# Kernel tuning notes

Measured on AMD Instinct MI355X. Metric: run time of the kernel, lower is better.

The kernel has to match this reference:

```python
"""Hybrid decoder layer (Hymba-style parallel head groups) with adaLN conditioning.

One layer:
  mod = SiLU(c) @ W_ada + b_ada -> (shift1, scale1, gate1, shift2, scale2, gate2)
  h   = RMSNorm(x) * (1 + scale1) + shift1
  u   = h @ W_in  (single combined projection; columns split among head groups)
    conv group (1024 ch):  y_conv = B * causal_depthwise_conv3(C * H)
    NSA group (8 heads x 128, 2 kv heads): compressed / selected / sliding-window
        branches, each with its own K/V columns, combined by sigmoid gates
  x   = x + gate1 * ([RMSNorm(y_conv) | RMSNorm(y_nsa)] @ W_out)
  h   = RMSNorm(x) * (1 + scale2) + shift2
  x   = x + gate2 * (relu(h @ W1)^2 @ W2)
Output: RMSNorm(x).
Inputs: x (BATCH, SEQ, D_MODEL), c (BATCH, D_MODEL), per-layer weights stacked on a
leading DEPTH axis. Output: (BATCH, SEQ, D_MODEL).
"""
import jax, jax.numpy as jnp
from jax import lax
import numpy as np

D_MODEL = 2048
BATCH = 4
SEQ = 8192
DEPTH = 1

D_MIX = D_MODEL
D_CONV = D_MIX // 2
CONV_WIDTH = 3
N_HEADS = 8
HEAD_DIM = 128
D_ATTN = N_HEADS * HEAD_DIM
N_KV_HEADS = 2
GQA_GROUP = N_HEADS // N_KV_HEADS
D_KV = N_KV_HEADS * HEAD_DIM
N_BRANCH = 3
CMP_LEN = 32
CMP_STRIDE = 16
CMP_HIDDEN = 256
SLC_LEN = 64
N_SLC = 16
WINDOW = 512
Q_BLOCK = 128
ROPE_THETA = 10000.0
D_FF = 4 * D_MODEL
EPS = 1e-6
FORCE_BONUS = 1e4
D_IN = 3 * D_CONV + D_ATTN + 2 * N_BRANCH * D_KV + N_BRANCH * N_HEADS


def rms_norm(x, g):
    xf = x.astype(jnp.float32)
    y = xf * lax.rsqrt(jnp.mean(xf * xf, axis=-1, keepdims=True) + EPS)
    return (y * g.astype(jnp.float32)).astype(x.dtype)


def modulate(h, shift, scale):
    return h * (1 + scale[:, None, :]) + shift[:, None, :]


def rope_tables(seq):
    inv = ROPE_THETA ** (-jnp.arange(0, HEAD_DIM, 2, dtype=jnp.float32) / HEAD_DIM)
    ang = jnp.arange(seq, dtype=jnp.float32)[:, None] * inv[None, :]
    return jnp.cos(ang), jnp.sin(ang)


def apply_rope(x, cos, sin):
    xf = x.astype(jnp.float32)
    x1, x2 = jnp.split(xf, 2, axis=-1)
    c = cos[:, None, :]
    s = sin[:, None, :]
    return jnp.concatenate([x1 * c - x2 * s, x2 * c + x1 * s], axis=-1).astype(x.dtype)


def masked_softmax(s, mask):
    s = jnp.where(mask, s, jnp.finfo(jnp.float32).min)
    p = jax.nn.softmax(s, axis=-1)
    return jnp.where(mask, p, 0.0)


def split_points():
    sizes = [D_CONV, D_CONV, D_CONV, D_ATTN] + [D_KV] * (2 * N_BRANCH) + [N_BRANCH * N_HEADS]
    return [int(v) for v in np.cumsum(sizes)[:-1]]


def short_conv_mixer(u_b, u_c, u_h, conv_w, conv_b):
    v = u_c * u_h
    S = v.shape[1]
    vp = jnp.pad(v, ((0, 0), (CONV_WIDTH - 1, 0), (0, 0)))
    z = conv_b + sum(conv_w[k] * vp[:, k:k + S] for k in range(CONV_WIDTH))
    return u_b * z


def compress(kv, pe, w1, w2):
    S = kv.shape[2]
    n_cmp = (S - CMP_LEN) // CMP_STRIDE + 1
    idx = jnp.arange(n_cmp)[:, None] * CMP_STRIDE + jnp.arange(CMP_LEN)[None, :]
    blocks = kv[:, :, idx, :] + pe
    flat = blocks.reshape(blocks.shape[:3] + (CMP_LEN * HEAD_DIM,))
    return jax.nn.gelu(flat @ w1) @ w2


def nsa_attention(q, k_cmp, v_cmp, k_slc, v_slc, k_win, v_win, gates):
    B, _, S, _ = q.shape
    n_cmp = k_cmp.shape[2]
    n_slc = S // SLC_LEN
    top = min(N_SLC, n_slc)
    n_qb = S // Q_BLOCK
    scale = HEAD_DIM ** -0.5
    cmp_end = jnp.arange(n_cmp) * CMP_STRIDE + CMP_LEN - 1
    ci = jnp.arange(n_cmp)[:, None]
    sj = jnp.arange(n_slc)[None, :]
    cmp_to_slc = ((ci * CMP_STRIDE <= sj * SLC_LEN + SLC_LEN - 1)
                  & (ci * CMP_STRIDE + CMP_LEN - 1 >= sj * SLC_LEN)).astype(jnp.float32)
    k_blocks = k_slc.reshape(B, N_KV_HEADS, n_slc, SLC_LEN, HEAD_DIM)
    v_blocks = v_slc.reshape(B, N_KV_HEADS, n_slc, SLC_LEN, HEAD_DIM)
    pad = ((0, 0), (0, 0), (WINDOW, 0), (0, 0))
    k_wp = jnp.pad(k_win, pad)
    v_wp = jnp.pad(v_win, pad)
    bi = jnp.arange(B)[:, None, None, None]
    gi = jnp.arange(N_KV_HEADS)[None, :, None, None]
    blk_ids = jnp.arange(n_slc)[None, :]
    in_blk = jnp.arange(SLC_LEN)

    def one_block(qb):
        qs = qb * Q_BLOCK
        t = qs + jnp.arange(Q_BLOCK)
        qbk = lax.dynamic_slice_in_dim(q, qs, Q_BLOCK, axis=2).reshape(
            B, N_KV_HEADS, GQA_GROUP, Q_BLOCK, HEAD_DIM)
        s = jnp.einsum('bgrqd,bgnd->bgrqn', qbk, k_cmp).astype(jnp.float32) * scale
        p_cmp = masked_softmax(s, cmp_end[None, :] <= t[:, None])
        o_cmp = jnp.einsum('bgrqn,bgnd->bgrqd', p_cmp.astype(v_cmp.dtype), v_cmp)
        imp = jnp.einsum('bgrqn,nj->bgqj', p_cmp, cmp_to_slc)
        cur = (t // SLC_LEN)[:, None]
        valid = blk_ids * SLC_LEN <= t[:, None]
        forced = (blk_ids == 0) | (blk_ids == cur) | (blk_ids == cur - 1)
        score = jnp.where(valid, imp + jnp.where(forced, FORCE_BONUS, 0.0), -1.0)
        _, sel = lax.top_k(score, top)
        k_sel = k_blocks[bi, gi, sel].reshape(B, N_KV_HEADS, Q_BLOCK, top * SLC_LEN, HEAD_DIM)
        v_sel = v_blocks[bi, gi, sel].reshape(B, N_KV_HEADS, Q_BLOCK, top * SLC_LEN, HEAD_DIM)
        pos = (sel[..., None] * SLC_LEN + in_blk).reshape(B, N_KV_HEADS, Q_BLOCK, top * SLC_LEN)
        s = jnp.einsum('bgrqd,bgqkd->bgrqk', qbk, k_sel).astype(jnp.float32) * scale
        p = masked_softmax(s, (pos <= t[:, None])[:, :, None])
        o_slc = jnp.einsum('bgrqk,bgqkd->bgrqd', p.astype(v_sel.dtype), v_sel)
        kw = lax.dynamic_slice_in_dim(k_wp, qs, WINDOW + Q_BLOCK, axis=2)
        vw = lax.dynamic_slice_in_dim(v_wp, qs, WINDOW + Q_BLOCK, axis=2)
        kpos = (qs - WINDOW + jnp.arange(WINDOW + Q_BLOCK))[None, :]
        wmask = (kpos >= 0) & (kpos <= t[:, None]) & (kpos > t[:, None] - WINDOW)
        s = jnp.einsum('bgrqd,bgkd->bgrqk', qbk, kw).astype(jnp.float32) * scale
        p = masked_softmax(s, wmask)
        o_win = jnp.einsum('bgrqk,bgkd->bgrqd', p.astype(vw.dtype), vw)
        g = lax.dynamic_slice_in_dim(gates, qs, Q_BLOCK, axis=1).reshape(
            B, Q_BLOCK, N_KV_HEADS, GQA_GROUP, N_BRANCH).transpose(0, 2, 3, 1, 4)
        return g[..., 0:1] * o_cmp + g[..., 1:2] * o_slc + g[..., 2:3] * o_win

    out = lax.map(one_block, jnp.arange(n_qb))
    return out.transpose(1, 0, 4, 2, 3, 5).reshape(B, S, D_ATTN)


def setup_inputs(seed: int = 0) -> dict:
    key = jax.random.key(seed)
    ks = jax.random.split(key, 24)
    f32 = jnp.float32

    def nrm(k, shape, s):
        return jax.random.normal(k, shape, f32) * s

    L = DEPTH
    return {
        "x": nrm(ks[0], (BATCH, SEQ, D_MODEL), 1.0),
        "c": nrm(ks[1], (BATCH, D_MODEL), 1.0),
        "w_ada": nrm(ks[2], (L, D_MODEL, 6 * D_MODEL), 0.5 * D_MODEL ** -0.5),
        "b_ada": nrm(ks[3], (L, 6 * D_MODEL), 0.02),
        "norm1_g": 1.0 + nrm(ks[4], (L, D_MODEL), 0.02),
        "w_in": nrm(ks[5], (L, D_MODEL, D_IN), D_MODEL ** -0.5),
        "conv_w": nrm(ks[6], (L, CONV_WIDTH, D_CONV), CONV_WIDTH ** -0.5),
        "conv_b": nrm(ks[7], (L, D_CONV), 0.02),
        "cmp_pe_k": nrm(ks[8], (L, CMP_LEN, HEAD_DIM), 0.1),
        "cmp_pe_v": nrm(ks[9], (L, CMP_LEN, HEAD_DIM), 0.1),
        "cmp_w1_k": nrm(ks[10], (L, CMP_LEN * HEAD_DIM, CMP_HIDDEN), (CMP_LEN * HEAD_DIM) ** -0.5),
        "cmp_w2_k": nrm(ks[11], (L, CMP_HIDDEN, HEAD_DIM), CMP_HIDDEN ** -0.5),
        "cmp_w1_v": nrm(ks[12], (L, CMP_LEN * HEAD_DIM, CMP_HIDDEN), (CMP_LEN * HEAD_DIM) ** -0.5),
        "cmp_w2_v": nrm(ks[13], (L, CMP_HIDDEN, HEAD_DIM), CMP_HIDDEN ** -0.5),
        "gnorm_conv_g": 1.0 + nrm(ks[14], (L, D_CONV), 0.02),
        "gnorm_attn_g": 1.0 + nrm(ks[15], (L, D_ATTN), 0.02),
        "w_out": nrm(ks[16], (L, D_MIX, D_MODEL), D_MIX ** -0.5),
        "norm2_g": 1.0 + nrm(ks[17], (L, D_MODEL), 0.02),
        "w_ff1": nrm(ks[18], (L, D_MODEL, D_FF), D_MODEL ** -0.5),
        "w_ff2": nrm(ks[19], (L, D_FF, D_MODEL), D_FF ** -0.5),
        "normf_g": 1.0 + nrm(ks[20], (D_MODEL,), 0.02),
    }


def reference(x, c, w_ada, b_ada, norm1_g, w_in, conv_w, conv_b, cmp_pe_k, cmp_pe_v,
              cmp_w1_k, cmp_w2_k, cmp_w1_v, cmp_w2_v, gnorm_conv_g, gnorm_attn_g,
              w_out, norm2_g, w_ff1, w_ff2, normf_g):
    B, S, _ = x.shape
    cos, sin = rope_tables(S)
    mod_all = jnp.einsum('bd,ldm->lbm', jax.nn.silu(c), w_ada) + b_ada[:, None, :]
    cuts = split_points()

    def kv_heads(t, rope):
        t = t.reshape(B, S, N_KV_HEADS, HEAD_DIM)
        if rope:
            t = apply_rope(t, cos, sin)
        return t.transpose(0, 2, 1, 3)

    for l in range(DEPTH):
        sh1, sc1, g1, sh2, sc2, g2 = jnp.split(mod_all[l], 6, axis=-1)
        h = modulate(rms_norm(x, norm1_g[l]), sh1, sc1)
        u = h @ w_in[l]
        u_b, u_c, u_h, q, kc, vc, ksl, vsl, kwn, vwn, gl = jnp.split(u, cuts, axis=-1)
        y_conv = short_conv_mixer(u_b, u_c, u_h, conv_w[l], conv_b[l])
        q = apply_rope(q.reshape(B, S, N_HEADS, HEAD_DIM), cos, sin).transpose(0, 2, 1, 3)
        k_cmp = compress(kv_heads(kc, True), cmp_pe_k[l], cmp_w1_k[l], cmp_w2_k[l])
        v_cmp = compress(kv_heads(vc, False), cmp_pe_v[l], cmp_w1_v[l], cmp_w2_v[l])
        gates = jax.nn.sigmoid(gl.astype(jnp.float32)).astype(x.dtype).reshape(
            B, S, N_HEADS, N_BRANCH)
        y_attn = nsa_attention(q, k_cmp, v_cmp, kv_heads(ksl, True), kv_heads(vsl, False),
                               kv_heads(kwn, True), kv_heads(vwn, False), gates)
        mixed = jnp.concatenate([rms_norm(y_conv, gnorm_conv_g[l]),
                                 rms_norm(y_attn, gnorm_attn_g[l])], axis=-1)
        x = x + g1[:, None, :] * (mixed @ w_out[l])
        h = modulate(rms_norm(x, norm2_g[l]), sh2, sc2)
        x = x + g2[:, None, :] * (jnp.square(jax.nn.relu(h @ w_ff1[l])) @ w_ff2[l])
    return rms_norm(x, normf_g)
```

## Files before the change

kernel.hip:

```cpp
#include <hip/hip_runtime.h>
#include <hip/hip_cooperative_groups.h>
#include <cstdint>
#include <cstdio>
namespace cg = cooperative_groups;


#define LAS __attribute__((address_space(3)))
typedef _Float16 h16;
typedef _Float16 half8 __attribute__((ext_vector_type(8)));
typedef _Float16 half4 __attribute__((ext_vector_type(4)));
typedef _Float16 half2v __attribute__((ext_vector_type(2)));
typedef float f32x4 __attribute__((ext_vector_type(4)));
typedef float f32x2 __attribute__((ext_vector_type(2)));
typedef unsigned u32x4 __attribute__((ext_vector_type(4)));
typedef unsigned u32x2 __attribute__((ext_vector_type(2)));

constexpr int NB = 4, SEQ = 8192, NT = NB * SEQ, DM = 2048, DIN = 5656, DINP = 5888, DFF = 8192;
constexpr int OFF_UB = 0, OFF_UC = 1024, OFF_UH = 2048, OFF_Q = 3072, OFF_KC = 4096, OFF_VC = 4352, OFF_KS = 4608, OFF_VS = 4864,
              OFF_KW = 5120, OFF_VW = 5376, OFF_GL = 5632;
constexpr float EPS = 1e-6f;
constexpr int NTHR = 512;
constexpr int LDS_BYTES = 136 * 1024;

constexpr size_t WS_BAR   = 0;
// ... 261 lines not shown
    LAS float* scr = (LAS float*)lds;
    unsigned char* ws = P.ws;
    for (int it = bid; it < P0_ITEMS; it += G) {
        if (it < P0_ADA) {
            LAS float* sc = scr;
            LAS float* red = scr + 8192;
            const float* c = P.in[1];
            for (int i = tid; i < 8192; i += NTHR) { const float v = c[i]; sc[i] = v / (1.f + __expf(-v)); }
            __syncthreads();
            const int cl = tid & 15, kg = tid >> 4;
            f32x4 a0 = {0, 0, 0, 0}, a1 = a0, a2 = a0, a3 = a0;
            const float* W = P.in[2] + 64 * it + 4 * cl;
#pragma unroll 8
            for (int k = kg; k < 2048; k += 32) { const f32x4 w = *(const f32x4*)(W + (size_t)k * 12288);
                a0 += sc[k] * w; a1 += sc[2048 + k] * w; a2 += sc[4096 + k] * w; a3 += sc[6144 + k] * w; }
#pragma unroll
            for (int j = 0; j < 4; ++j) { red[(kg * 4 + 0) * 64 + 4 * cl + j] = a0[j]; red[(kg * 4 + 1) * 64 + 4 * cl + j] = a1[j];
                red[(kg * 4 + 2) * 64 + 4 * cl + j] = a2[j]; red[(kg * 4 + 3) * 64 + 4 * cl + j] = a3[j]; }
            __syncthreads();
            if (tid < 256) { const int b = tid >> 6, col = tid & 63; float s = 0.f;
                for (int q = 0; q < 32; ++q) s += red[(q * 4 + b) * 64 + col];
                ((float*)(ws + WS_MOD))[b * 12288 + 64 * it + col] = s + P.in[3][64 * it + col]; }
            __syncthreads();
        } else if (it < P0_OFF_TWIN) {
            const int q = it - P0_OFF_B1, kv = q >> 5, part = q & 31;
            const float* pe = P.in[8 + kv]; const float* W1 = P.in[kv ? 12 : 10];
            const int col = tid & 255, kh = tid >> 8; float s = 0.f;
            for (int k = 128 * part + 64 * kh; k < 128 * part + 64 * kh + 64; ++k) s += pe[k] * W1[(size_t)k * 256 + col];
            scr[tid] = s; __syncthreads();
            if (tid < 256) ((float*)(ws + WS_B1P))[(kv * 32 + part) * 256 + tid] = scr[tid] + scr[tid + 256];
            __syncthreads();
        } else if (it < P0_OFF_TWOUT) transpose_tile(P.in[5], DM, DIN, DINP, (h16*)(ws + WS_WIN), it - P0_OFF_TWIN, scr, tid);
        else if (it < P0_OFF_TW1)     transpose_tile(P.in[16], DM, DM, DM, (h16*)(ws + WS_WOUT), it - P0_OFF_TWOUT, scr, tid, true);
        else if (it < P0_OFF_TW2)     transpose_tile(P.in[18], DM, DFF, DFF, (h16*)(ws + WS_W1), it - P0_OFF_TW1, scr, tid, true);
        else if (it < P0_OFF_TC1K)    transpose_tile(P.in[19], DFF, DM, DM, (h16*)(ws + WS_W2), it - P0_OFF_TW2, scr, tid, true);
        else if (it < P0_OFF_TC1V)    transpose_tile(P.in[10], 4096, 256, 256, (h16*)(ws + WS_CW1K), it - P0_OFF_TC1K, scr, tid);
        else if (it < P0_OFF_TC2K)    transpose_tile(P.in[12], 4096, 256, 256, (h16*)(ws + WS_CW1V), it - P0_OFF_TC1V, scr, tid);
        else if (it < P0_OFF_TC2V)    transpose_tile(P.in[11], 256, 128, 128, (h16*)(ws + WS_CW2K), it - P0_OFF_TC2K, scr, tid);
        else                          transpose_tile(P.in[13], 256, 128, 128, (h16*)(ws + WS_CW2V), it - P0_OFF_TC2V, scr, tid);
    }
}

template <bool BF, bool IN_F16> __device__ __forceinline__ void norm_mod_rows(const void* __restrict__ Xv, const float* __restrict__ gw, const float* __restrict__ mod, int sh_off, int sc_off,
                                              h16* __restrict__ H, int G, int bid) {
    const int lane = threadIdx.x & 63, wave = threadIdx.x >> 6;
    for (int r = bid * 8 + wave; r < NT; r += G * 8) {
        const int b = r >> 13; f32x4 v[8]; float ss = 0.f;
        if (IN_F16) { const h16* xr = (const h16*)Xv + (size_t)r * DM;
#pragma unroll
            for (int i = 0; i < 8; ++i) { const half4 hv = *(const half4*)(xr + 4 * (lane + 64 * i)); v[i] = (f32x4){(float)hv[0], (float)hv[1], (float)hv[2], (float)hv[3]}; } }
        else { const float* xr = (const float*)Xv + (size_t)r * DM;
#pragma unroll
            for (int i = 0; i < 8; ++i) v[i] = *(const f32x4*)(xr + 4 * (lane + 64 * i)); }
#pragma unroll
        for (int i = 0; i < 8; ++i) ss += v[i][0] * v[i][0] + v[i][1] * v[i][1] + v[i][2] * v[i][2] + v[i][3] * v[i][3];
        ss = wave_sum(ss); const float rstd = rsqrtf(ss * (1.f / DM) + EPS);
        const float* mb = mod + (size_t)b * 12288;
#pragma unroll
        for (int i = 0; i < 8; ++i) { const int c = 4 * (lane + 64 * i);
            const f32x4 g = *(const f32x4*)(gw + c), sh = *(const f32x4*)(mb + sh_off + c), sc = *(const f32x4*)(mb + sc_off + c);
            const f32x4 o = (v[i] * rstd) * g * (1.f + sc) + sh;
            u32x2 w; w.x = pg8::pk2<BF>(o[0], o[1]); w.y = pg8::pk2<BF>(o[2], o[3]);
            *(u32x2*)(H + (size_t)r * DM + c) = w; }
    }
}
__device__ __forceinline__ void final_norm_rows(const h16* __restrict__ X, float* __restrict__ O, const float* __restrict__ gw, int G, int bid) {
    const int lane = threadIdx.x & 63, wave = threadIdx.x >> 6;
    for (int r = bid * 8 + wave; r < NT; r += G * 8) {
        const h16* xr = X + (size_t)r * DM; f32x4 v[8]; float ss = 0.f;
#pragma unroll
        for (int i = 0; i < 8; ++i) { const half4 hv = *(const half4*)(xr + 4 * (lane + 64 * i)); v[i] = (f32x4){(float)hv[0], (float)hv[1], (float)hv[2], (float)hv[3]};
            ss += v[i][0] * v[i][0] + v[i][1] * v[i][1] + v[i][2] * v[i][2] + v[i][3] * v[i][3]; }
        ss = wave_sum(ss); const float rstd = rsqrtf(ss * (1.f / DM) + EPS);
#pragma unroll
        for (int i = 0; i < 8; ++i) { const int c = 4 * (lane + 64 * i); const f32x4 g = *(const f32x4*)(gw + c); *(f32x4*)(O + (size_t)r * DM + c) = (v[i] * rstd) * g; }
    }
}

__device__ __forceinline__ void post_u_rows(const Ptrs& P, int G, int bid) {
    const int lane = threadIdx.x & 63, wave = threadIdx.x >> 6;
    h16* U = (h16*)(P.ws + WS_U); h16* MIX = (h16*)(P.ws + WS_H);
    const float* cw = P.in[6]; const float* cb = P.in[7]; const float* gcv = P.in[14];
    const int hsel = lane >> 3, c8 = lane & 7;
    float inv[8];
#pragma unroll
    for (int e = 0; e < 8; ++e) inv[e] = (float)exp2(-(double)(8 * c8 + e) * (13.287712379549449 / 64.0));
    float wcb[16], wc0[16], wc1[16], wc2[16], wg[16];
#pragma unroll
    for (int hf = 0; hf < 2; ++hf)
#pragma unroll
        for (int j = 0; j < 8; ++j) { const int ch = 512 * hf + 8 * lane + j; wcb[8 * hf + j] = cb[ch]; wc0[8 * hf + j] = cw[ch]; wc1[8 * hf + j] = cw[1024 + ch]; wc2[8 * hf + j] = cw[2048 + ch]; wg[8 * hf + j] = gcv[ch]; }
    for (int r = bid * 8 + wave; r < NT; r += G * 8) {
        const int pos = r & (SEQ - 1); h16* u = U + (size_t)r * DINP;
        float cs[8], sn[8];
#pragma unroll
        for (int e = 0; e < 8; ++e) { const float ang = (float)pos * inv[e];
            double rev = (double)ang * 0.15915494309189535; rev -= __builtin_rint(rev);
            const float rf = (float)rev; cs[e] = __builtin_amdgcn_cosf(rf); sn[e] = __builtin_amdgcn_sinf(rf); }
#pragma unroll
        for (int rd = 0; rd < 2; ++rd) {
            const int base = rd == 0 ? OFF_Q + 128 * hsel : (hsel < 2 ? OFF_KC + 128 * hsel : (hsel < 4 ? OFF_KS + 128 * (hsel - 2) : OFF_KW + 128 * (hsel - 4)));
            if (rd == 0 || hsel < 6) {
                const half8 x1 = *(const half8*)(u + base + 8 * c8), x2 = *(const half8*)(u + base + 64 + 8 * c8); half8 o1, o2;
#pragma unroll
                for (int e = 0; e < 8; ++e) { const float a = (float)x1[e], bq = (float)x2[e]; o1[e] = (h16)(a * cs[e] - bq * sn[e]); o2[e] = (h16)(bq * cs[e] + a * sn[e]); }
                *(half8*)(u + base + 8 * c8) = o1; *(half8*)(u + base + 64 + 8 * c8) = o2; }
        }
        float y[16]; float ss = 0.f;
#pragma unroll
        for (int hf = 0; hf < 2; ++hf) {
            const int ch = 512 * hf + 8 * lane;
            const half8 ub = *(const half8*)(u + OFF_UB + ch), c0 = *(const half8*)(u + OFF_UC + ch), h0 = *(const half8*)(u + OFF_UH + ch);
            half8 c1 = c0 * (h16)0, h1 = c1, c2 = c1, h2 = c1;
            if (pos >= 1) { c1 = *(const half8*)(u - DINP + OFF_UC + ch); h1 = *(const half8*)(u - DINP + OFF_UH + ch); }
            if (pos >= 2) { c2 = *(const half8*)(u - 2 * DINP + OFF_UC + ch); h2 = *(const half8*)(u - 2 * DINP + OFF_UH + ch); }
#pragma unroll
            for (int j = 0; j < 8; ++j) {
                const float v0 = (float)c0[j] * (float)h0[j], v1 = (float)c1[j] * (float)h1[j], v2 = (float)c2[j] * (float)h2[j];
                const float z = wcb[8 * hf + j] + wc0[8 * hf + j] * v2 + wc1[8 * hf + j] * v1 + wc2[8 * hf + j] * v0;
                const float yy = (float)ub[j] * z; y[8 * hf + j] = yy; ss += yy * yy; }
        }
        ss = wave_sum(ss); const float rstd = rsqrtf(ss * (1.f / 1024.f) + EPS);
#pragma unroll
        for (int hf = 0; hf < 2; ++hf) { const int ch = 512 * hf + 8 * lane; float f[8];
#pragma unroll
            for (int j = 0; j < 8; ++j) f[j] = y[8 * hf + j] * rstd * wg[8 * hf + j];
            u32x4 o; o.x = pg8::pk_bf2(f[0], f[1]); o.y = pg8::pk_bf2(f[2], f[3]); o.z = pg8::pk_bf2(f[4], f[5]); o.w = pg8::pk_bf2(f[6], f[7]);
            *(u32x4*)(MIX + (size_t)r * DM + ch) = o; }
    }
}

__device__ __forceinline__ float gelu_tanh(float x) {
    const float z = 0.7978845608028654f * (x + 0.044715f * x * x * x);
    const float e = __expf(2.f * z);
    const float th = 1.f - 2.f / (e + 1.f);
    return 0.5f * x * (1.f + th);
}
__device__ __forceinline__ void compress_phase(const Ptrs& P, LAS unsigned char* lds, int G, int bid) {
    const int tid = threadIdx.x, lane = tid & 63, w = tid >> 6, fr = lane & 15, fq = lane >> 4;
    const h16* U = (const h16*)(P.ws + WS_U);
    LAS h16* hid = (LAS h16*)lds;
    for (int unit = bid; unit < 256; unit += G) {
        const int kv = unit >> 7, bg = (unit >> 4) & 7, nb = unit & 15, b = bg >> 1, g = bg & 1, n0 = nb * 32;
        const h16* W1t = (const h16*)(P.ws + (kv ? WS_CW1V : WS_CW1K));
        const h16* W2t = (const h16*)(P.ws + (kv ? WS_CW2V : WS_CW2K));
        const float* b1p = (const float*)(P.ws + WS_B1P) + kv * 32 * 256;
        h16* OUT = (h16*)(P.ws + (kv ? WS_VCMP : WS_KCMP)) + (size_t)bg * 512 * 128;
        const int coff = (kv ? OFF_VC : OFF_KC) + g * 128;
        f32x4 acc[2][2];
#pragma unroll
        for (int i = 0; i < 2; ++i)
#pragma unroll
            for (int j = 0; j < 2; ++j) acc[i][j] = (f32x4){0.f, 0.f, 0.f, 0.f};
        half8 fa[4][4][2], fb[2][4][2];
        const h16* arow[2];
#pragma unroll
        for (int mt = 0; mt < 2; ++mt) arow[mt] = U + (size_t)(b * SEQ + 16 * (n0 + 16 * mt + fr)) * DINP + coff + 8 * fq;
        const h16* brow[2];
#pragma unroll
        for (int nt = 0; nt < 2; ++nt) brow[nt] = W1t + (size_t)(32 * w + 16 * nt + fr) * 4096 + 8 * fq;
#define CP_LOADA(buf_, pos_) do { _Pragma("unroll") for (int mt = 0; mt < 2; ++mt) { const int t0 = 16 * (n0 + 16 * mt + fr); const int pc = (t0 + (pos_) < SEQ) ? (pos_) : (SEQ - 1 - t0); \
            _Pragma("unroll") for (int ks = 0; ks < 4; ++ks) fa[buf_][ks][mt] = *(const half8*)(arow[mt] + (size_t)pc * DINP + 32 * ks); } } while (0)
#define CP_LOADB(buf_, pos_) do { _Pragma("unroll") for (int ks = 0; ks < 4; ++ks) _Pragma("unroll") for (int nt = 0; nt < 2; ++nt) fb[buf_][ks][nt] = *(const half8*)(brow[nt] + (pos_) * 128 + 32 * ks); } while (0)
#define CP_MMA(ba_, bb_) do { _Pragma("unroll") for (int ks = 0; ks < 4; ++ks) _Pragma("unroll") for (int mt = 0; mt < 2; ++mt) _Pragma("unroll") for (int nt = 0; nt < 2; ++nt) \
            acc[mt][nt] = __builtin_amdgcn_mfma_f32_16x16x32_f16(fa[ba_][ks][mt], fb[bb_][ks][nt], acc[mt][nt], 0, 0, 0); } while (0)
        CP_LOADA(0, 0); CP_LOADB(0, 0); CP_LOADA(1, 1); CP_LOADA(2, 2);
#pragma unroll 1
        for (int pos = 0; pos < 32; pos += 4) {
            CP_LOADB(1, pos + 1); CP_LOADA(3, pos + 3); CP_MMA(0, 0);
            CP_LOADB(0, pos + 2); if (pos + 4 < 32) CP_LOADA(0, pos + 4); CP_MMA(1, 1);
            CP_LOADB(1, pos + 3); if (pos + 5 < 32) CP_LOADA(1, pos + 5); CP_MMA(2, 0);
            if (pos + 4 < 32) CP_LOADB(0, pos + 4); if (pos + 6 < 32) CP_LOADA(2, pos + 6); CP_MMA(3, 1);
        }
#undef CP_LOADA
#undef CP_LOADB
#undef CP_MMA
#pragma unroll
        for (int nt = 0; nt < 2; ++nt) { const int col = 32 * w + 16 * nt + fr; float bias = 0.f;
            { float bp[8];
#pragma unroll
              for (int q = 0; q < 8; ++q) bp[q] = b1p[(8 * fq + q) * 256 + col];
              bias = ((bp[0] + bp[1]) + (bp[2] + bp[3])) + ((bp[4] + bp[5]) + (bp[6] + bp[7]));
              bias += __shfl_xor(bias, 16); bias += __shfl_xor(bias, 32); }
#pragma unroll
            for (int mt = 0; mt < 2; ++mt)
#pragma unroll
                for (int j = 0; j < 4; ++j) hid[(16 * mt + 4 * fq + j) * 264 + col] = (h16)gelu_tanh(acc[mt][nt][j] + bias); }
        __syncthreads();
        f32x4 acc2[2]; acc2[0] = (f32x4){0.f, 0.f, 0.f, 0.f}; acc2[1] = acc2[0];
#pragma unroll
        for (int ks = 0; ks < 8; ++ks) {
            const half8 bb = *(const half8*)(W2t + (size_t)(16 * w + fr) * 256 + 32 * ks + 8 * fq);
#pragma unroll
            for (int mt = 0; mt < 2; ++mt) { const half8 a = *(const LAS half8*)(hid + (16 * mt + fr) * 264 + 32 * ks + 8 * fq);
                acc2[mt] = __builtin_amdgcn_mfma_f32_16x16x32_f16(a, bb, acc2[mt], 0, 0, 0); }
        }
#pragma unroll
        for (int mt = 0; mt < 2; ++mt)
#pragma unroll
            for (int j = 0; j < 4; ++j) OUT[(size_t)(n0 + 16 * mt + 4 * fq + j) * 128 + 16 * w + fr] = (h16)acc2[mt][j];
        __syncthreads();
    }
}

typedef short s16x4 __attribute__((ext_vector_type(4)));
typedef short s16x8 __attribute__((ext_vector_type(8)));
template <bool a0, bool a1> __device__ __forceinline__ void af_qk(const LAS unsigned char* kbuf, const unsigned (&kl)[4], const half8 (&qf)[2][4], f32x4 (&s)[2][4]) {
    const LAS unsigned char* ka[4];
    { int _ln; asm volatile("v_mov_b32 %0, %1" : "=v"(_ln) : "v"(kl[0]));
      const int fr_ = _ln & 15, e_ = (_ln >> 4) ^ fr_;
#pragma unroll
      for (int ks = 0; ks < 4; ++ks) ka[ks] = kbuf + fr_ * 256 + ((e_ ^ (4 * ks)) << 4); }
    half8 kf[2][4];
#pragma unroll
    for (int ks = 0; ks < 4; ++ks) kf[0][ks] = *(const LAS half8*)(ka[ks]);
#pragma unroll
    for (int kt = 0; kt < 4; ++kt) {
        if (kt < 3) {
#pragma unroll
            for (int ks = 0; ks < 4; ++ks) kf[(kt + 1) & 1][ks] = *(const LAS half8*)(ka[ks] + (kt + 1) * 4096); }
        s[0][kt] = (f32x4){0.f, 0.f, 0.f, 0.f}; s[1][kt] = (f32x4){0.f, 0.f, 0.f, 0.f};
#pragma unroll
        for (int ks = 0; ks < 4; ++ks) {
            if (a0) s[0][kt] = __builtin_amdgcn_mfma_f32_16x16x32_f16(kf[kt & 1][ks], qf[0][ks], s[0][kt], 0, 0, 0);
            if (a1) s[1][kt] = __builtin_amdgcn_mfma_f32_16x16x32_f16(kf[kt & 1][ks], qf[1][ks], s[1][kt], 0, 0, 0); }
        __builtin_amdgcn_sched_barrier(0);
    }
}
template <bool a0, bool a1> __device__ __forceinline__ void af_pv(const LAS unsigned char* vbuf, unsigned vl0, int z, const half8 (&pf)[2][2], f32x4 (&o)[2][8]) {
    const unsigned rb = (unsigned)(__UINTPTR_TYPE__)(vbuf + vl0);
    s16x4 vr[2][8];
#define AF_VLOAD(buf_, dt_) asm volatile("ds_read_b64_tr_b16 %0, %8\n\tds_read_b64_tr_b16 %1, %8 offset:4096\n\tds_read_b64_tr_b16 %2, %8 offset:8192\n\tds_read_b64_tr_b16 %3, %8 offset:12288\n\t" \
        "ds_read_b64_tr_b16 %4, %9\n\tds_read_b64_tr_b16 %5, %9 offset:4096\n\tds_read_b64_tr_b16 %6, %9 offset:8192\n\tds_read_b64_tr_b16 %7, %9 offset:12288" \
        : "=&v"(vr[buf_][0]), "=&v"(vr[buf_][1]), "=&v"(vr[buf_][2]), "=&v"(vr[buf_][3]), "=&v"(vr[buf_][4]), "=&v"(vr[buf_][5]), "=&v"(vr[buf_][6]), "=&v"(vr[buf_][7]) \
        : "v"(rb + ((unsigned)((dt_) ^ z) << 5)), "v"(rb + ((unsigned)(((dt_) + 1) ^ z) << 5)) : "memory")
#define AF_VWAIT(buf_, n_) asm volatile("s_waitcnt lgkmcnt(" #n_ ")" : "+v"(vr[buf_][0]), "+v"(vr[buf_][1]), "+v"(vr[buf_][2]), "+v"(vr[buf_][3]), "+v"(vr[buf_][4]), "+v"(vr[buf_][5]), "+v"(vr[buf_][6]), "+v"(vr[buf_][7]) :: "memory")
#define AF_VMMA(buf_, dt0_) do { _Pragma("unroll") for (int dd = 0; dd < 2; ++dd) _Pragma("unroll") for (int kp = 0; kp < 2; ++kp) { \
            const s16x4 lo = vr[buf_][4 * dd + 2 * kp], hi = vr[buf_][4 * dd + 2 * kp + 1]; \
            s16x8 v8; v8[0] = lo[0]; v8[1] = lo[1]; v8[2] = lo[2]; v8[3] = lo[3]; v8[4] = hi[0]; v8[5] = hi[1]; v8[6] = hi[2]; v8[7] = hi[3]; \
            const half8 vf = __builtin_bit_cast(half8, v8); \
            if (a0) o[0][(dt0_) + dd] = __builtin_amdgcn_mfma_f32_16x16x32_f16(vf, pf[0][kp], o[0][(dt0_) + dd], 0, 0, 0); \
            if (a1) o[1][(dt0_) + dd] = __builtin_amdgcn_mfma_f32_16x16x32_f16(vf, pf[1][kp], o[1][(dt0_) + dd], 0, 0, 0); } \
        __builtin_amdgcn_sched_barrier(0); } while (0)
    AF_VLOAD(0, 0); AF_VLOAD(1, 2);
    AF_VWAIT(0, 8); AF_VMMA(0, 0); AF_VLOAD(0, 4);
    AF_VWAIT(1, 8); AF_VMMA(1, 2); AF_VLOAD(1, 6);
    AF_VWAIT(0, 8); AF_VMMA(0, 4);
    AF_VWAIT(1, 0); AF_VMMA(1, 6);
#undef AF_VMMA
#undef AF_VLOAD
#undef AF_VWAIT
}
__device__ __forceinline__ void af_maskraw(f32x4 (&s)[4], int mbase, int mstep, int fq, int hi, int lo) {
#pragma unroll
    for (int kt = 0; kt < 4; ++kt)
#pragma unroll
        for (int jj = 0; jj < 4; ++jj) { const int met = mbase + mstep * (16 * kt + 4 * fq + jj); s[kt][jj] = (met <= hi && met > lo) ? s[kt][jj] : -3.0e38f; }
}
__device__ __forceinline__ float af_colmax(const f32x4 (&s)[4]) {
    float v = -1.0e30f;
#pragma unroll
    for (int kt = 0; kt < 4; ++kt) v = fmaxf(v, fmaxf(fmaxf(s[kt][0], s[kt][1]), fmaxf(s[kt][2], s[kt][3])));
    v = fmaxf(v, __shfl_xor(v, 16)); v = fmaxf(v, __shfl_xor(v, 32)); return v;
}
__device__ __forceinline__ void af_pack(const f32x4 (&s)[4], half8 (&pf)[2]) {
#pragma unroll
    for (int kp = 0; kp < 2; ++kp) { half8 h;
#pragma unroll
        for (int jj = 0; jj < 4; ++jj) { h[jj] = (h16)s[2 * kp][jj]; h[4 + jj] = (h16)s[2 * kp + 1][jj]; }
        pf[kp] = h; }
}
__device__ __forceinline__ float af_rawmax(const f32x4 (&s)[4]) {
    float v = fmaxf(fmaxf(s[0][0], s[0][1]), fmaxf(s[0][2], s[0][3]));
#pragma unroll
    for (int kt = 1; kt < 4; ++kt) v = fmaxf(v, fmaxf(fmaxf(s[kt][0], s[kt][1]), fmaxf(s[kt][2], s[kt][3])));
    v = fmaxf(v, __shfl_xor(v, 16)); v = fmaxf(v, __shfl_xor(v, 32)); return v;
}
__device__ __forceinline__ void af_online_fast(f32x4 (&s)[4], bool colsel, float& m, float& l, f32x4 (&o)[8], half8 (&pf)[2], float SC) {
    float lm = fmaxf(fmaxf(s[0][0], s[0][1]), fmaxf(s[0][2], s[0][3]));
#pragma unroll
    for (int kt = 1; kt < 4; ++kt) lm = fmaxf(lm, fmaxf(fmaxf(s[kt][0], s[kt][1]), fmaxf(s[kt][2], s[kt][3])));
    if (__ballot(colsel && (lm * SC > m + 8.f)) != 0ull) {
        float v = lm; v = fmaxf(v, __shfl_xor(v, 16)); v = fmaxf(v, __shfl_xor(v, 32));
        const float mloc = colsel ? v * SC : -1.0e30f;
        const float mn = fmaxf(m, mloc); const float al = __builtin_amdgcn_exp2f(m - mn); m = mn;
        l *= al;
#pragma unroll
        for (int dt = 0; dt < 8; ++dt) o[dt] *= al;
    }
    const float bias = colsel ? -m : -1.0e30f; float ps = 0.f;
#pragma unroll
    for (int kt = 0; kt < 4; ++kt)
#pragma unroll
        for (int jj = 0; jj < 4; ++jj) { const float p = __builtin_amdgcn_exp2f(__builtin_fmaf(s[kt][jj], SC, bias)); s[kt][jj] = p; ps += p; }
    l += ps;
    af_pack(s, pf);
}
__device__ __forceinline__ float af_write(float* Y, size_t row, int colbase, const f32x4 (&o)[8], float sc, bool accumulate) {
    float ss = 0.f;
#pragma unroll
    for (int dt = 0; dt < 8; ++dt) { float* p = Y + row * 1024 + colbase + 16 * dt; f32x4 v = o[dt] * sc; if (accumulate) v += *(const f32x4*)p; *(f32x4*)p = v;
        ss += (v[0] * v[0] + v[1] * v[1]) + (v[2] * v[2] + v[3] * v[3]); }
    return ss;
}
__device__ __forceinline__ float af_sigmoid(float x) { return 1.f / (1.f + __expf(-x)); }

template <bool A0, bool A1>
__device__ __forceinline__ void af_tile_online(const LAS unsigned char* stage, const unsigned (&kl)[4], unsigned vl0, int vz, const half8 (&qf)[2][4], f32x4 (&s)[2][4],
                                               float (&m)[2], float (&l)[2], f32x4 (&o)[2][8], bool needmask, int mbase, int fq, const int (&hi)[2], const int (&lo)[2], float SC) {
    af_qk<A0, A1>(stage, kl, qf, s);
    half8 pf[2][2];
    if (A0) { if (needmask) af_maskraw(s[0], mbase, 1, fq, hi[0], lo[0]); af_online_fast(s[0], hi[0] >= 0, m[0], l[0], o[0], pf[0], SC); } else { pf[0][0] = qf[0][0]; pf[0][1] = qf[0][0]; }
    if (A1) { if (needmask) af_maskraw(s[1], mbase, 1, fq, hi[1], lo[1]); af_online_fast(s[1], hi[1] >= 0, m[1], l[1], o[1], pf[1], SC); } else { pf[1][0] = qf[1][0]; pf[1][1] = qf[1][0]; }
    af_pv<A0, A1>(stage + 16384, vl0, vz, pf, o);
}
#define AF_ISSUE(st_, kb_, vb_, gs_, r0_, needv_) do { int _ln; asm volatile("v_mov_b32 %0, %1" : "=v"(_ln) : "v"(lane)); \
      _Pragma("unroll") for (int _c = 0; _c < 2; ++_c) { const int _row = 8 * w + 4 * _c + (_ln >> 4); \
      const h16* _kp = (kb_) + (size_t)((r0_) + _row) * (gs_) + (((_ln & 15) ^ (_row & 15)) << 3); \
      __builtin_amdgcn_global_load_lds((const unsigned*)_kp, (LAS unsigned*)(lds + (st_) * 32768 + (2 * w + _c) * 1024), 16, 0, 0); \
      if (needv_) { const h16* _vp = (vb_) + (size_t)((r0_) + _row) * (gs_) + (((_ln & 15) ^ (2 * (_row & 7))) << 3); \
      __builtin_amdgcn_global_load_lds((const unsigned*)_vp, (LAS unsigned*)(lds + (st_) * 32768 + 16384 + (2 * w + _c) * 1024), 16, 0, 0); } } } while (0)
#define AF_WAITV(n) asm volatile("s_waitcnt vmcnt(" #n ")" ::: "memory")
#define AF_BAR() do { __builtin_amdgcn_s_barrier(); asm volatile("" ::: "memory"); } while (0)

__device__ __forceinline__ void attn_fast(const Ptrs& P, LAS unsigned char* lds, int G, int bid) {
    const int tid = threadIdx.x, lane = tid & 63, w = __builtin_amdgcn_readfirstlane(tid >> 6), fr = lane & 15, fq = lane >> 4, qi = fr >> 2, hh = fr & 3;
    LAS float* IMP = (LAS float*)(lds + 98304) + w * (8 * 132);
    LAS unsigned* SELM = (LAS unsigned*)(lds + 132096);
    const h16* U = (const h16*)(P.ws + WS_U); float* Y = (float*)(P.ws + WS_YACC);
// ... 297 lines not shown
```

Before: 4.160 ms.

## Stage compress-phase A tile in swizzled LDS instead of per-position global loads

The compression MLP's first GEMM used to reload overlapping token rows from global memory for every window position. It now cooperatively stages the 528 contiguous token rows for the block into LDS once, using an XOR swizzle to avoid bank conflicts. The MMA loop reads A fragments from LDS while the B weights stay triple-buffered in registers. This removes redundant global traffic from the overlapping windows, at the cost of extra LDS use, two added barriers and a large register staging array.

```diff
diff --git a/kernel.hip b/kernel.hip
--- a/kernel.hip
+++ b/kernel.hip
@@ -437,29 +437,38 @@
         for (int i = 0; i < 2; ++i)
 #pragma unroll
             for (int j = 0; j < 2; ++j) acc[i][j] = (f32x4){0.f, 0.f, 0.f, 0.f};
-        half8 fa[4][4][2], fb[2][4][2];
-        const h16* arow[2];
-#pragma unroll
-        for (int mt = 0; mt < 2; ++mt) arow[mt] = U + (size_t)(b * SEQ + 16 * (n0 + 16 * mt + fr)) * DINP + coff + 8 * fq;
+        {   const h16* abase = U + (size_t)b * SEQ * DINP + coff;
+            u32x4 st[17];
+#pragma unroll
+            for (int i = 0; i < 17; ++i) { const int c = tid + 512 * i; const int row = c >> 4, ch = c & 15; int tok = 512 * nb + row; tok = tok < SEQ ? tok : SEQ - 1;
+                if (c < 528 * 16) st[i] = *(const u32x4*)(abase + (size_t)tok * DINP + 8 * ch); }
+#pragma unroll
+            for (int i = 0; i < 17; ++i) { const int c = tid + 512 * i; const int row = c >> 4, ch = c & 15;
+                if (c < 528 * 16) *(LAS u32x4*)(lds + row * 256 + ((ch ^ ((row >> 4) & 15)) << 4)) = st[i]; }
+        }
+        half8 fb[3][4][2];
         const h16* brow[2];
 #pragma unroll
         for (int nt = 0; nt < 2; ++nt) brow[nt] = W1t + (size_t)(32 * w + 16 * nt + fr) * 4096 + 8 * fq;
-#define CP_LOADA(buf_, pos_) do { _Pragma("unroll") for (int mt = 0; mt < 2; ++mt) { const int t0 = 16 * (n0 + 16 * mt + fr); const int pc = (t0 + (pos_) < SEQ) ? (pos_) : (SEQ - 1 - t0); \
-            _Pragma("unroll") for (int ks = 0; ks < 4; ++ks) fa[buf_][ks][mt] = *(const half8*)(arow[mt] + (size_t)pc * DINP + 32 * ks); } } while (0)
 #define CP_LOADB(buf_, pos_) do { _Pragma("unroll") for (int ks = 0; ks < 4; ++ks) _Pragma("unroll") for (int nt = 0; nt < 2; ++nt) fb[buf_][ks][nt] = *(const half8*)(brow[nt] + (pos_) * 128 + 32 * ks); } while (0)
-#define CP_MMA(ba_, bb_) do { _Pragma("unroll") for (int ks = 0; ks < 4; ++ks) _Pragma("unroll") for (int mt = 0; mt < 2; ++mt) _Pragma("unroll") for (int nt = 0; nt < 2; ++nt) \
-            acc[mt][nt] = __builtin_amdgcn_mfma_f32_16x16x32_f16(fa[ba_][ks][mt], fb[bb_][ks][nt], acc[mt][nt], 0, 0, 0); } while (0)
-        CP_LOADA(0, 0); CP_LOADB(0, 0); CP_LOADA(1, 1); CP_LOADA(2, 2);
+#define CP_MMA(bb_, pos_) do { half8 fa[4][2]; _Pragma("unroll") for (int mt = 0; mt < 2; ++mt) { const int rl = 16 * (16 * mt + fr) + (pos_); const int sw = (fr + ((pos_) >> 4)) & 15; \
+            _Pragma("unroll") for (int ks = 0; ks < 4; ++ks) fa[ks][mt] = *(const LAS half8*)(lds + rl * 256 + (((4 * ks + fq) ^ sw) << 4)); } \
+            _Pragma("unroll") for (int ks = 0; ks < 4; ++ks) _Pragma("unroll") for (int mt = 0; mt < 2; ++mt) _Pragma("unroll") for (int nt = 0; nt < 2; ++nt) \
+            acc[mt][nt] = __builtin_amdgcn_mfma_f32_16x16x32_f16(fa[ks][mt], fb[bb_][ks][nt], acc[mt][nt], 0, 0, 0); } while (0)
+        CP_LOADB(0, 0); CP_LOADB(1, 1);
+        __syncthreads();
 #pragma unroll 1
-        for (int pos = 0; pos < 32; pos += 4) {
-            CP_LOADB(1, pos + 1); CP_LOADA(3, pos + 3); CP_MMA(0, 0);
-            CP_LOADB(0, pos + 2); if (pos + 4 < 32) CP_LOADA(0, pos + 4); CP_MMA(1, 1);
-            CP_LOADB(1, pos + 3); if (pos + 5 < 32) CP_LOADA(1, pos + 5); CP_MMA(2, 0);
-            if (pos + 4 < 32) CP_LOADB(0, pos + 4); if (pos + 6 < 32) CP_LOADA(2, pos + 6); CP_MMA(3, 1);
+        for (int pos = 0; pos < 33; pos += 3) {
+            if (pos + 2 < 32) CP_LOADB(2, pos + 2);
+            CP_MMA(0, pos);
+            if (pos + 3 < 32) CP_LOADB(0, pos + 3);
+            if (pos + 1 < 32) CP_MMA(1, pos + 1);
+            if (pos + 4 < 32) CP_LOADB(1, pos + 4);
+            if (pos + 2 < 32) CP_MMA(2, pos + 2);
         }
-#undef CP_LOADA
 #undef CP_LOADB
 #undef CP_MMA
+        __syncthreads();
 #pragma unroll
         for (int nt = 0; nt < 2; ++nt) { const int col = 32 * w + 16 * nt + fr; float bias = 0.f;
             { float bp[8];
```

Result: no change. 4.147 ms, median of 2 (-0.3%).
